# Kernel tuning notes

Measured on AMD Instinct MI355X. Metric: run time of the kernel, lower is better.

The kernel has to match this reference:

```python
import jax, jax.numpy as jnp
from jax import lax


D_MODEL = 1024
BATCH = 4
SEQ = 8192
DEPTH = 2

GRID_W = 64
CTX_LEN = 256
N_MIXERS = 2
NORM_EPS = 1e-6
ATTN_HEADS = 16
ATTN_KV_HEADS = 4
HEAD_DIM = D_MODEL // ATTN_HEADS
ATTN_GROUP = ATTN_HEADS // ATTN_KV_HEADS
Q_WIDTH = ATTN_HEADS * HEAD_DIM
KV_WIDTH = ATTN_KV_HEADS * HEAD_DIM
QKV_WIDTH = Q_WIDTH + 2 * KV_WIDTH
AXIS_DIM = HEAD_DIM // 2
ROPE_THETA = 10000.0
Q_BLOCK = 128
HGRN_WIDTH = D_MODEL
HGRN_EXPAND = 128
HGRN_HEADS = HGRN_WIDTH // HGRN_EXPAND
HGRN_DK = HGRN_EXPAND
HGRN_DV = HGRN_WIDTH // HGRN_HEADS
HGRN_CHUNK = 64
FFN_HIDDEN = ((8 * D_MODEL // 3 + 255) // 256) * 256
N_ATTN_LAYERS = (DEPTH + 1) // 2
N_HGRN_LAYERS = DEPTH // 2


def rms_norm(x, w):
    xf = x.astype(jnp.float32)
    y = xf * lax.rsqrt(jnp.mean(xf * xf, axis=-1, keepdims=True) + NORM_EPS)
    return (y * w.astype(jnp.float32)).astype(x.dtype)


def modulate(h, shift, scale):
    return h * (1.0 + scale) + shift


def axial_rope_tables(n_tokens):
    rows = n_tokens // GRID_W
    row_pos = jnp.repeat(jnp.arange(rows), GRID_W).astype(jnp.float32)
    col_pos = jnp.tile(jnp.arange(GRID_W), rows).astype(jnp.float32)
    inv_freq = ROPE_THETA ** (-(jnp.arange(AXIS_DIM // 2, dtype=jnp.float32) * 2.0 / AXIS_DIM))
    ang_r = row_pos[:, None] * inv_freq
    ang_c = col_pos[:, None] * inv_freq
    return (jnp.cos(ang_r), jnp.sin(ang_r), jnp.cos(ang_c), jnp.sin(ang_c))


def rotate_half(x, cos, sin):
    x1, x2 = jnp.split(x, 2, axis=-1)
    return jnp.concatenate([x1 * cos - x2 * sin, x2 * cos + x1 * sin], axis=-1)


def apply_axial_rope(x, rope):
    cos_r, sin_r, cos_c, sin_c = rope
    xf = x.astype(jnp.float32)
    xr, xc = jnp.split(xf, 2, axis=-1)
    out = jnp.concatenate([rotate_half(xr, cos_r, sin_r), rotate_half(xc, cos_c, sin_c)], axis=-1)
    return out.astype(x.dtype)


def gqa_attend(q, k, v):
    s = jnp.einsum('bkgqd,bksd->bkgqs', q, k, preferred_element_type=jnp.float32) * (HEAD_DIM ** -0.5)
    p = jax.nn.softmax(s, axis=-1).astype(v.dtype)
    return jnp.einsum('bkgqs,bksd->bkgqd', p, v)


def attention_mixer(h_lat, h_ctx, w_qkv, q_norm, k_norm, w_o, rope, with_ctx_out):
    b, n, _ = h_lat.shape
    m = h_ctx.shape[1]
    w_q, w_kv = w_qkv[:, :Q_WIDTH], w_qkv[:, Q_WIDTH:]

    def queries(h):
        t = h.shape[1]
        q = (h @ w_q).reshape(b, t, ATTN_KV_HEADS, ATTN_GROUP, HEAD_DIM).transpose(0, 2, 3, 1, 4)
        return rms_norm(q, q_norm)

    def keys_values(h):
        t = h.shape[1]
        k, v = jnp.split(h @ w_kv, 2, axis=-1)
        k = k.reshape(b, t, ATTN_KV_HEADS, HEAD_DIM).transpose(0, 2, 1, 3)
        v = v.reshape(b, t, ATTN_KV_HEADS, HEAD_DIM).transpose(0, 2, 1, 3)
        return rms_norm(k, k_norm), v

    q_l = apply_axial_rope(queries(h_lat), rope)
    k_l, v_l = keys_values(h_lat)
    k_l = apply_axial_rope(k_l, rope)
    k_c, v_c = keys_values(h_ctx)
    k_all = jnp.concatenate([k_c, k_l], axis=2)
    v_all = jnp.concatenate([v_c, v_l], axis=2)

    nb = n // Q_BLOCK
    q_blocks = q_l.reshape(b, ATTN_KV_HEADS, ATTN_GROUP, nb, Q_BLOCK, HEAD_DIM).transpose(3, 0, 1, 2, 4, 5)
    o_blocks = lax.map(lambda qb: gqa_attend(qb, k_all, v_all), q_blocks)
    o_l = o_blocks.transpose(1, 0, 4, 2, 3, 5).reshape(b, n, Q_WIDTH)
    y_l = o_l @ w_o
    if not with_ctx_out:
        return y_l, None
    o_c = gqa_attend(queries(h_ctx), k_c, v_c)
    y_c = o_c.transpose(0, 3, 1, 2, 4).reshape(b, m, Q_WIDTH) @ w_o
    return y_l, y_c


def hgrn2_chunk_scan(q, k, log_f, v, s0):
    b, h, n, dk = q.shape
    dv = v.shape[-1]
    nc = n // HGRN_CHUNK

    def to_chunks(a):
        return a.reshape(b, h, nc, HGRN_CHUNK, a.shape[-1]).transpose(2, 0, 1, 3, 4)

    mask = jnp.tril(jnp.ones((HGRN_CHUNK, HGRN_CHUNK), dtype=bool))[None, None, :, :, None]

    def step(state, inp):
        qc, kc, gc, vc = inp
        L = jnp.cumsum(gc, axis=2)
        o_inter = jnp.einsum('bhtk,bhkv->bhtv', qc * jnp.exp(L), state)
        diff = L[:, :, :, None, :] - L[:, :, None, :, :]
        decay = jnp.where(mask, jnp.exp(jnp.where(mask, diff, 0.0)), 0.0)
        a = jnp.einsum('bhtk,bhtsk,bhsk->bhts', qc, decay, kc)
        o_intra = jnp.einsum('bhts,bhsv->bhtv', a, vc)
        L_end = L[:, :, -1:, :]
        new_state = jnp.exp(L_end[:, :, 0, :])[..., None] * state + jnp.einsum(
            'bhsk,bhsv->bhkv', kc * jnp.exp(L_end - L), vc)
        return new_state, o_inter + o_intra

    s_final, o = lax.scan(step, s0, (to_chunks(q), to_chunks(k), to_chunks(log_f), to_chunks(v)))
    return o.transpose(1, 2, 0, 3, 4).reshape(b, h, n, dv), s_final


def hgrn2_final_state(k, log_f, v):
    L = jnp.cumsum(log_f, axis=2)
    return jnp.einsum('bhsk,bhsv->bhkv', k * jnp.exp(L[:, :, -1:, :] - L), v)


def hgrn2_mixer(h_lat, h_ctx, w_in, lb, out_norm, w_o, with_ctx_out):
    b = h_lat.shape[0]

    def heads(a):
        return a.reshape(b, a.shape[1], HGRN_HEADS, -1).transpose(0, 2, 1, 3).astype(jnp.float32)

    def gates(z):
        f = lb + (1.0 - lb) * jax.nn.sigmoid(z.astype(jnp.float32))
        return heads(jnp.log(f)), heads(1.0 - f)

    def recurrent_inputs(h):
        z_fw, z_bw, v = jnp.split(h @ w_in[:, 2 * HGRN_WIDTH:], 3, axis=-1)
        g_fw, k_fw = gates(z_fw)
        g_bw, k_bw = gates(z_bw)
        return g_fw, k_fw, g_bw, k_bw, heads(v)

    def query_gate(h):
        q, g = jnp.split(h @ w_in[:, :2 * HGRN_WIDTH], 2, axis=-1)
        return heads(q), g

    def flip(a):
        return jnp.flip(a, axis=2)

    def readout(o, g):
        t = o.shape[2]
        o = rms_norm(o.transpose(0, 2, 1, 3), out_norm.reshape(HGRN_HEADS, HGRN_DV))
        o = o * jax.nn.sigmoid(g.astype(jnp.float32)).reshape(b, t, HGRN_HEADS, HGRN_DV)
        return o.reshape(b, t, HGRN_WIDTH).astype(h_lat.dtype) @ w_o

    zeros = jnp.zeros((b, HGRN_HEADS, HGRN_DK, HGRN_DV), jnp.float32)
    gc_fw, kc_fw, gc_bw, kc_bw, vc = recurrent_inputs(h_ctx)
    y_c = None
    if with_ctx_out:
        qc, gate_c = query_gate(h_ctx)
        oc_fw, s_fw = hgrn2_chunk_scan(qc, kc_fw, gc_fw, vc, zeros)
        oc_bw, s_bw = hgrn2_chunk_scan(flip(qc), flip(kc_bw), flip(gc_bw), flip(vc), zeros)
        y_c = readout(oc_fw + flip(oc_bw), gate_c)
    else:
        s_fw = hgrn2_final_state(kc_fw, gc_fw, vc)
        s_bw = hgrn2_final_state(flip(kc_bw), flip(gc_bw), flip(vc))

    q, gate = query_gate(h_lat)
    g_fw, k_fw, g_bw, k_bw, v = recurrent_inputs(h_lat)
    o_fw, _ = hgrn2_chunk_scan(q, k_fw, g_fw, v, s_fw)
    o_bw, _ = hgrn2_chunk_scan(flip(q), flip(k_bw), flip(g_bw), flip(v), s_bw)
    return readout(o_fw + flip(o_bw), gate), y_c


def swiglu(h, w_in, w_out):
    a, u = jnp.split(h @ w_in, 2, axis=-1)
    return (jax.nn.silu(a) * u) @ w_out


def setup_inputs(seed: int = 0) -> dict:
    key = jax.random.key(seed)
    ks = jax.random.split(key, 19)
    D = D_MODEL

    def nrm(k, shape, scale):
        return jax.random.normal(k, shape, jnp.float32) * scale

    return {
        'x': nrm(ks[0], (BATCH, SEQ, D), 1.0),
        'c': nrm(ks[1], (BATCH, D), 1.0),
        'ctx': nrm(ks[2], (BATCH, CTX_LEN, D), 1.0),
        'c_ctx': nrm(ks[3], (D,), 1.0),
        'ada_w': nrm(ks[4], (DEPTH, D, 6 * D), 0.5 * D ** -0.5),
        'ada_b': nrm(ks[5], (DEPTH, 6 * D), 0.02),
        'norm_mix_w': 1.0 + nrm(ks[6], (DEPTH, D), 0.05),
        'norm_ffn_w': 1.0 + nrm(ks[7], (DEPTH, D), 0.05),
        'attn_w_qkv': nrm(ks[8], (N_ATTN_LAYERS, D, QKV_WIDTH), D ** -0.5),
        'attn_q_norm': 1.0 + nrm(ks[9], (N_ATTN_LAYERS, HEAD_DIM), 0.05),
        'attn_k_norm': 1.0 + nrm(ks[10], (N_ATTN_LAYERS, HEAD_DIM), 0.05),
        'attn_w_o': nrm(ks[11], (N_ATTN_LAYERS, Q_WIDTH, D), Q_WIDTH ** -0.5),
        'hgrn_w_in': nrm(ks[12], (N_HGRN_LAYERS, D, 5 * HGRN_WIDTH), D ** -0.5),
        'hgrn_lb_logits': nrm(ks[13], (DEPTH, HGRN_WIDTH), 0.5),
        'hgrn_out_norm': 1.0 + nrm(ks[14], (N_HGRN_LAYERS, HGRN_WIDTH), 0.05),
        'hgrn_w_o': nrm(ks[15], (N_HGRN_LAYERS, HGRN_WIDTH, D), HGRN_WIDTH ** -0.5),
        'ffn_w_in': nrm(ks[16], (DEPTH, D, 2 * FFN_HIDDEN), D ** -0.5),
        'ffn_w_out': nrm(ks[17], (DEPTH, FFN_HIDDEN, D), FFN_HIDDEN ** -0.5),
        'final_norm_w': 1.0 + nrm(ks[18], (D,), 0.05),
    }


def reference(x, c, ctx, c_ctx, ada_w, ada_b, norm_mix_w, norm_ffn_w, attn_w_qkv, attn_q_norm,
              attn_k_norm, attn_w_o, hgrn_w_in, hgrn_lb_logits, hgrn_out_norm, hgrn_w_o,
              ffn_w_in, ffn_w_out, final_norm_w):
    n = x.shape[1]
    rope = axial_rope_tables(n)
    p = jax.nn.softmax(hgrn_lb_logits.astype(jnp.float32), axis=0)
    lower_bounds = jnp.cumsum(p, axis=0) - p[0:1]

    h, hc = x, ctx
    for i in range(DEPTH):
        last = i == DEPTH - 1
        mod_l = (jax.nn.silu(c) @ ada_w[i] + ada_b[i])[:, None, :]
        mod_c = (jax.nn.silu(c_ctx) @ ada_w[i] + ada_b[i])[None, None, :]
        sh1_l, sc1_l, gt1_l, sh2_l, sc2_l, gt2_l = jnp.split(mod_l, 6, axis=-1)
        sh1_c, sc1_c, gt1_c, sh2_c, sc2_c, gt2_c = jnp.split(mod_c, 6, axis=-1)

        hn_l = modulate(rms_norm(h, norm_mix_w[i]), sh1_l, sc1_l)
        hn_c = modulate(rms_norm(hc, norm_mix_w[i]), sh1_c, sc1_c)
        if i % N_MIXERS == 0:
            j = i // N_MIXERS
            y_l, y_c = attention_mixer(hn_l, hn_c, attn_w_qkv[j], attn_q_norm[j], attn_k_norm[j],
                                       attn_w_o[j], rope, not last)
        else:
            j = i // N_MIXERS
            y_l, y_c = hgrn2_mixer(hn_l, hn_c, hgrn_w_in[j], lower_bounds[i], hgrn_out_norm[j],
                                   hgrn_w_o[j], not last)

        h = h + gt1_l * y_l
        h = h + gt2_l * swiglu(modulate(rms_norm(h, norm_ffn_w[i]), sh2_l, sc2_l), ffn_w_in[i], ffn_w_out[i])
        if not last:
            hc = hc + gt1_c * y_c
            hc = hc + gt2_c * swiglu(modulate(rms_norm(hc, norm_ffn_w[i]), sh2_c, sc2_c),
                                     ffn_w_in[i], ffn_w_out[i])
    return rms_norm(h, final_norm_w)
```

## Files before the change

kernel.hip:

```cpp
#include <hip/hip_cooperative_groups.h>
namespace cg = cooperative_groups;
#include <hip/hip_runtime.h>
#include <cstdio>
#include <cstdint>
namespace pg8 {
#define PG8_LAS __attribute__((address_space(3)))
typedef unsigned short bf16_t;
typedef short bf16x8 __attribute__((ext_vector_type(8)));
typedef float f32x4 __attribute__((ext_vector_type(4)));
typedef unsigned u32x4 __attribute__((ext_vector_type(4)));
constexpr int BM = 256, BK = 64, HALF = 128, HTB = HALF * BK * 2  , STAGE_BYTES = 8 * HTB, NXCD = 8, WGM = 8;

__host__ __device__ __forceinline__ int lds_byte(int r, int c) { const int st = (r >> 4) * 2 + (c >> 5), rr = r & 15, cc = c & 31, ob = rr * 64 + cc * 2; return st * 1024 + (ob ^ (((ob >> 9) & 1) << 5)); }
__host__ __device__ __forceinline__ void stage_rc(int b, int& R, int& C) { const int st = b / 1024, sb = b % 1024, swz = sb ^ (((sb >> 9) & 1) << 5); R = (st >> 1) * 16 + swz / 64; C = (st & 1) * 32 + (swz % 64) / 2; }
__host__ __device__ __forceinline__ int perm32(int rho) { const int n = rho >> 4, i = rho & 15; return 8 * (i >> 2) + 4 * n + (i & 3); }

struct Unit { int pm, pn; };
struct Gemm { const bf16_t* A; const bf16_t* Bt; int M, N, K; };

struct StaticOrder {
    int nM, nN, nwg, G, c;
    __host__ __device__ void init(int M, int N, int G_, int c_) { nM = M / BM; nN = N / BM; nwg = nM * nN; G = G_; c = c_; }
    __host__ __device__ bool next(int i, Unit& u) const {
        const long L = (long)i * G + c; if (L >= nwg) return false;
// ... 57 lines not shown
#pragma unroll
                            for (int j = 0; j < 4; ++j) { const float rev = __builtin_amdgcn_fractf((float)pos * ifr[j]); c[j] = __builtin_amdgcn_cosf(rev); s[j] = __builtin_amdgcn_sinf(rev); }
                            const f32x4 x1 = x[bj][0], x2 = x[bj][1];
                            x[bj][0] = x1 * c - x2 * s; x[bj][1] = x2 * c + x1 * s;
                        }
                    }
#pragma unroll
                    for (int bj = 0; bj < 2; ++bj)
#pragma unroll
                        for (int n = 0; n < 2; ++n) x[bj][n] = x[bj][n] * osc;
                }
                bf16_t* dst;
                if (pn < 4) dst = Q + (size_t)r * 1024 + pn * 256 + 64 * wc;
                else { const size_t kr = (size_t)b * KVROWS + (lat ? 256 + t : t); dst = (isk ? Kall : Vall) + kr * 256 + 64 * wc; }
#pragma unroll
                for (int bj = 0; bj < 2; ++bj)
#pragma unroll
                    for (int n = 0; n < 2; ++n) { u32x2 p; p.x = cvt_pk_bf16(x[bj][n][0], x[bj][n][1]); p.y = cvt_pk_bf16(x[bj][n][2], x[bj][n][3]); *(u32x2*)(dst + 32 * bj + 16 * n + 4 * fq) = p; }
                asm volatile("" ::: "memory");
            }
    }
};

struct EpiResid {
    static constexpr bool PERM = true, AFTER_DRAIN = false;
    const float* base_lat; const float* base_ctx; float* out_lat; float* out_ctx; const float* gate;
    __device__ __forceinline__ void operator()(const f32x4 (&acc)[2][2][4][2], const Unit& u, int wr, int wc, int fr, int fq) const {
        const int rowt = u.pm * BM; const bool lat = rowt < NLAT; const int vec = lat ? (rowt >> 13) : 4;
        const float* bp = lat ? base_lat + (size_t)rowt * 1024 : base_ctx + (size_t)(rowt - NLAT) * 1024;
        float* op = lat ? out_lat + (size_t)rowt * 1024 : out_ctx + (size_t)(rowt - NLAT) * 1024;
        const int col0 = u.pn * BM + wc * 32 + 8 * fq;
#pragma unroll
        for (int bj = 0; bj < 2; ++bj) {
            const int cc = col0 + bj * HALF;
            const f32x4 g0 = *(const f32x4*)(gate + vec * 6144 + cc), g1 = *(const f32x4*)(gate + vec * 6144 + cc + 4);
#pragma unroll
            for (int ai = 0; ai < 2; ++ai)
#pragma unroll
                for (int m = 0; m < 4; ++m) { const size_t off = (size_t)(ai * HALF + wr * 64 + m * 16 + fr) * 1024 + cc;
                    const f32x4 hn0 = *(const f32x4*)(bp + off) + g0 * acc[ai][bj][m][0], hn1 = *(const f32x4*)(bp + off + 4) + g1 * acc[ai][bj][m][1];
                    *(f32x4*)(op + off) = hn0; *(f32x4*)(op + off + 4) = hn1; }
            asm volatile("" ::: "memory");
        }
    }
};

struct EpiResidFinal {
    static constexpr bool PERM = true, AFTER_DRAIN = false;
    const float* base; float* out; const float* gate; float* SS; unsigned* cnt; const float* fw; PG8_LAS float* red;
    __device__ __forceinline__ void operator()(const f32x4 (&acc)[2][2][4][2], const Unit& u, int wr, int wc, int fr, int fq) const {
        const int rowt = u.pm * BM, vec = rowt >> 13;
        const float* bp = base + (size_t)rowt * 1024; float* op = out + (size_t)rowt * 1024;
        const int col0 = u.pn * BM + wc * 32 + 8 * fq;
        float ss[8];
#pragma unroll
        for (int q = 0; q < 8; ++q) ss[q] = 0.f;
#pragma unroll
        for (int bj = 0; bj < 2; ++bj) {
            const int cc = col0 + bj * HALF;
            const f32x4 g0 = *(const f32x4*)(gate + vec * 6144 + cc), g1 = *(const f32x4*)(gate + vec * 6144 + cc + 4);
#pragma unroll
            for (int ai = 0; ai < 2; ++ai)
#pragma unroll
                for (int m = 0; m < 4; ++m) { const size_t off = (size_t)(ai * HALF + wr * 64 + m * 16 + fr) * 1024 + cc;
                    const f32x4 hn0 = *(const f32x4*)(bp + off) + g0 * acc[ai][bj][m][0], hn1 = *(const f32x4*)(bp + off + 4) + g1 * acc[ai][bj][m][1];
                    *(f32x4*)(op + off) = hn0; *(f32x4*)(op + off + 4) = hn1;
                    ss[ai * 4 + m] += ((hn0[0] * hn0[0] + hn0[1] * hn0[1]) + (hn0[2] * hn0[2] + hn0[3] * hn0[3])) + ((hn1[0] * hn1[0] + hn1[1] * hn1[1]) + (hn1[2] * hn1[2] + hn1[3] * hn1[3])); }
            asm volatile("" ::: "memory");
        }
#pragma unroll
        for (int q = 0; q < 8; ++q) { float s = ss[q]; s += __shfl_xor(s, 16); s += __shfl_xor(s, 32);
            if (fq == 0) red[((q >> 2) * HALF + wr * 64 + (q & 3) * 16 + fr) * 4 + wc] = s; }
        asm volatile("s_waitcnt lgkmcnt(0)" ::: "memory"); __builtin_amdgcn_s_barrier(); asm volatile("" ::: "memory");
        const int lane = fq * 16 + fr;
        if (lane < 32) { const int row = (wr * 4 + wc) * 32 + lane; const f32x4 p = *(const PG8_LAS f32x4*)(red + row * 4); atomicAdd(SS + rowt + row, (p[0] + p[1]) + (p[2] + p[3])); }
        asm volatile("s_waitcnt vmcnt(0)" ::: "memory"); __builtin_amdgcn_s_barrier(); asm volatile("" ::: "memory");
        if (threadIdx.x == 0) __hip_atomic_fetch_add(cnt + u.pm, 1u, __ATOMIC_RELAXED, __HIP_MEMORY_SCOPE_AGENT);
        { unsigned sp = 0; while ((unsigned)__builtin_amdgcn_readfirstlane(__hip_atomic_load(cnt + u.pm, __ATOMIC_RELAXED, __HIP_MEMORY_SCOPE_AGENT)) < 4u) { __builtin_amdgcn_s_sleep(2); if (++sp > (1u << 22)) break; } }
        asm volatile("" ::: "memory");
#pragma unroll
        for (int q = 0; q < 8; ++q) { const unsigned b = __hip_atomic_load((const unsigned*)SS + rowt + (q >> 2) * HALF + wr * 64 + (q & 3) * 16 + fr, __ATOMIC_RELAXED, __HIP_MEMORY_SCOPE_AGENT);
            ss[q] = rsqrtf(__builtin_bit_cast(float, b) * (1.0f / 1024.0f) + 1e-6f); }
#pragma unroll
        for (int bj = 0; bj < 2; ++bj) {
            const int cc = col0 + bj * HALF;
            const f32x4 w0 = *(const f32x4*)(fw + cc), w1 = *(const f32x4*)(fw + cc + 4);
#pragma unroll
            for (int ai = 0; ai < 2; ++ai)
#pragma unroll
                for (int m = 0; m < 4; ++m) { const size_t off = (size_t)(ai * HALF + wr * 64 + m * 16 + fr) * 1024 + cc;
                    const f32x4 hn0 = *(const f32x4*)(op + off), hn1 = *(const f32x4*)(op + off + 4);
                    *(f32x4*)(op + off) = hn0 * ss[ai * 4 + m] * w0; *(f32x4*)(op + off + 4) = hn1 * ss[ai * 4 + m] * w1; }
            asm volatile("" ::: "memory");
        }
    }
};

struct EpiResidN {
    static constexpr bool PERM = true, AFTER_DRAIN = false;
    const float* base_lat; const float* base_ctx; float* out_lat; float* out_ctx; const float* gate;
    bf16_t* XNr; float* SS; const float* nw; const float* sc;
    PG8_LAS float* red;
    __device__ __forceinline__ void operator()(const f32x4 (&acc)[2][2][4][2], const Unit& u, int wr, int wc, int fr, int fq) const {
        const int rowt = u.pm * BM; const bool lat = rowt < NLAT; const int vec = lat ? (rowt >> 13) : 4;
        const float* bp = lat ? base_lat + (size_t)rowt * 1024 : base_ctx + (size_t)(rowt - NLAT) * 1024;
        float* op = lat ? out_lat + (size_t)rowt * 1024 : out_ctx + (size_t)(rowt - NLAT) * 1024;
        const int col0 = u.pn * BM + wc * 32 + 8 * fq;
        float ss[8];
#pragma unroll
        for (int q = 0; q < 8; ++q) ss[q] = 0.f;
#pragma unroll
        for (int bj = 0; bj < 2; ++bj) {
            const int cc = col0 + bj * HALF;
            const f32x4 g0 = *(const f32x4*)(gate + vec * 6144 + cc), g1 = *(const f32x4*)(gate + vec * 6144 + cc + 4);
            const f32x4 gm0 = *(const f32x4*)(nw + cc) * (*(const f32x4*)(sc + vec * 6144 + cc) + 1.0f), gm1 = *(const f32x4*)(nw + cc + 4) * (*(const f32x4*)(sc + vec * 6144 + cc + 4) + 1.0f);
#pragma unroll
            for (int ai = 0; ai < 2; ++ai)
#pragma unroll
                for (int m = 0; m < 4; ++m) { const int rl = ai * HALF + wr * 64 + m * 16 + fr; const size_t off = (size_t)rl * 1024 + cc;
                    const f32x4 hn0 = *(const f32x4*)(bp + off) + g0 * acc[ai][bj][m][0], hn1 = *(const f32x4*)(bp + off + 4) + g1 * acc[ai][bj][m][1];
                    *(f32x4*)(op + off) = hn0; *(f32x4*)(op + off + 4) = hn1;
                    ss[ai * 4 + m] += ((hn0[0] * hn0[0] + hn0[1] * hn0[1]) + (hn0[2] * hn0[2] + hn0[3] * hn0[3])) + ((hn1[0] * hn1[0] + hn1[1] * hn1[1]) + (hn1[2] * hn1[2] + hn1[3] * hn1[3]));
                    const f32x4 y0 = hn0 * gm0, y1 = hn1 * gm1; u32x4 p; p.x = cvt_pk_bf16(y0[0], y0[1]); p.y = cvt_pk_bf16(y0[2], y0[3]); p.z = cvt_pk_bf16(y1[0], y1[1]); p.w = cvt_pk_bf16(y1[2], y1[3]);
                    *(u32x4*)(XNr + (size_t)rowt * 1024 + off) = p; }
            asm volatile("" ::: "memory");
        }
#pragma unroll
        for (int q = 0; q < 8; ++q) { float s = ss[q]; s += __shfl_xor(s, 16); s += __shfl_xor(s, 32);
            if (fq == 0) red[((q >> 2) * HALF + wr * 64 + (q & 3) * 16 + fr) * 4 + wc] = s; }
        asm volatile("s_waitcnt lgkmcnt(0)" ::: "memory"); __builtin_amdgcn_s_barrier(); asm volatile("" ::: "memory");
        const int lane = fq * 16 + fr;
        if (lane < 32) { const int row = (wr * 4 + wc) * 32 + lane; const f32x4 p = *(const PG8_LAS f32x4*)(red + row * 4); atomicAdd(SS + rowt + row, (p[0] + p[1]) + (p[2] + p[3])); }
    }
};

__device__ __forceinline__ float silu_f(float a) { return a * __builtin_amdgcn_rcpf(1.0f + __expf(-a)); }
struct EpiSwiGLU {
    static constexpr bool PERM = true, AFTER_DRAIN = false;
    bf16_t* O; const float* SS; const float* shw;
    __device__ __forceinline__ void operator()(const f32x4 (&acc)[2][2][4][2], const Unit& u, int wr, int wc, int fr, int fq) const {
        const int row0 = u.pm * BM + wr * 64 + fr, hc0 = u.pn * HALF + wc * 32 + 8 * fq;
        const int vec = (u.pm * BM < NLAT) ? ((u.pm * BM) >> 13) : 4;
        f32x4 sa0 = {0.f, 0.f, 0.f, 0.f}, sa1 = sa0, su0 = sa0, su1 = sa0;
        if (SS) { const float* sp = shw + vec * 5632 + u.pn * BM + wc * 32 + 8 * fq; sa0 = *(const f32x4*)sp; sa1 = *(const f32x4*)(sp + 4); su0 = *(const f32x4*)(sp + HALF); su1 = *(const f32x4*)(sp + HALF + 4); }
        float rs8[8];
#pragma unroll
        for (int q = 0; q < 8; ++q) rs8[q] = SS ? SS[row0 + (q >> 2) * HALF + (q & 3) * 16] : 0.f;
// ... 429 lines not shown
    asm volatile("s_waitcnt lgkmcnt(0)":::"memory");
    #pragma unroll
    for(int i=0;i<4;++i){const int row=i*8+(lane>>3),ch=lane&7; const u32x4 v=*(const u32x4*)(stg+row*64+ch*8); ATTN_STORE16(Ow+(long)row*QP+ch*8,v);} }
  asm volatile("s_waitcnt lgkmcnt(0)\n\ts_barrier":::"memory");
  #undef DMA_K
  #undef DMA_V
  #undef CMASK
  #undef START
  #undef RESC
  #undef ROT
}
constexpr int ATTN_LDS_BYTES=LDS_BYTES;
#undef SBAR
#undef WAIT_BAR
}
constexpr int NWAVES = 8;
constexpr int NLAT = 32768, NCTX = 1024, MALL = NLAT + NCTX, DM = 1024, SEQ = 8192, CTXL = 256, KVROWS = 8448, FFH = 2816;
constexpr size_t MiB = 1u << 20;
constexpr size_t WS_MOD = 0, WS_ROPE = 256 * 1024, WS_BAR = 280 * 1024, WS_SS = 296 * 1024, WS_SHW = 51 * MiB + 512 * 1024;
constexpr size_t WS_XN2 = 304 * MiB;
constexpr size_t WS_WQKV = 1 * MiB, WS_WO = 4 * MiB, WS_F1A = 6 * MiB, WS_F2A = 17 * MiB, WS_HIN = 23 * MiB, WS_HO = 33 * MiB, WS_F1B = 35 * MiB, WS_F2B = 46 * MiB, WS_HCTX = 52 * MiB, WS_XN = 56 * MiB;
constexpr size_t WS_U = 1 * MiB, WS_D = 18 * MiB;
constexpr size_t WS_QO = 122 * MiB, WS_K = 188 * MiB, WS_V = 205 * MiB, WS_HID0 = 122 * MiB;
constexpr size_t WS_HQ = 122 * MiB, WS_HG = 186 * MiB, WS_HV = 250 * MiB, WS_LFW = 314 * MiB, WS_LBW = 378 * MiB, WS_OFW = 442 * MiB, WS_OBW = 56 * MiB, WS_OG = 122 * MiB, WS_HID1 = 186 * MiB;
constexpr size_t WS_HVC = 506 * MiB, WS_LFWC = 508 * MiB, WS_LBWC = 510 * MiB;
constexpr size_t WS_END = 512 * MiB;
static_assert(WS_HQ == pg8::OFF_HQ && WS_HG == pg8::OFF_HG && WS_HV == pg8::OFF_HV && WS_LFW == pg8::OFF_LFW && WS_LBW == pg8::OFF_LBW && WS_HVC == pg8::OFF_HVC && WS_LFWC == pg8::OFF_LFWC && WS_LBWC == pg8::OFF_LBWC, "EpiHgrnIn offsets");
constexpr size_t F1_ELEMS = (size_t)2 * FFH * DM, F2_ELEMS = (size_t)DM * FFH;
constexpr int RING_BYTES = 131072, LDS_BYTES = 147456;

#define LAS __attribute__((address_space(3)))
typedef unsigned short bf16;
typedef unsigned v4u __attribute__((ext_vector_type(4)));
typedef unsigned v2u __attribute__((ext_vector_type(2)));
typedef float f32x4 __attribute__((ext_vector_type(4)));
typedef float f32x16 __attribute__((ext_vector_type(16)));
typedef short bf16x8 __attribute__((ext_vector_type(8)));
typedef float f32x2_t __attribute__((ext_vector_type(2)));
typedef __bf16 bf16x2_t __attribute__((ext_vector_type(2)));
__device__ __forceinline__ unsigned pk2(float lo, float hi) { f32x2_t v = {lo, hi}; bf16x2_t b = __builtin_convertvector(v, bf16x2_t); return __builtin_bit_cast(unsigned, b); }
__device__ __forceinline__ unsigned short f2bf(float f) { return (unsigned short)(pk2(f, 0.f) & 0xffffu); }
__device__ __forceinline__ float bf2f(unsigned short h) { return __builtin_bit_cast(float, (unsigned)h << 16); }
__device__ __forceinline__ float h2f(unsigned short h) { return (float)__builtin_bit_cast(_Float16, h); }
__device__ __forceinline__ float wave_sum(float v) {
#pragma unroll
    for (int o = 1; o < 64; o <<= 1) v += __shfl_xor(v, o);
    return v;
// ... 435 lines not shown
typedef __attribute__((address_space(4))) Args KArgs;
__device__ __forceinline__ int fresh_v(int t) { asm volatile("" : "+v"(t)); return t; }
__device__ __forceinline__ int fresh_s(int t) { asm volatile("" : "+s"(t)); return t; }
__global__ void __launch_bounds__(NWAVES * 64, 2) mk_fwd(Args args) {
    extern __shared__ __attribute__((aligned(16))) unsigned char lds_raw[];
    LAS unsigned char* lds = (LAS unsigned char*)lds_raw;
    cg::grid_group grid = cg::this_grid();
#define PHASE_IDS() const int tid = fresh_v((int)threadIdx.x), lane = tid & 63, wave = __builtin_amdgcn_readfirstlane(tid >> 6); (void)lane; (void)wave; \
    const int G = fresh_s((int)gridDim.x), bx = fresh_s((int)blockIdx.x); const int vcu = (G % 8 == 0) ? (bx % 8) * (G / 8) + bx / 8 : bx; (void)vcu; \
    const int gw = vcu * NWAVES + wave, NGW = G * NWAVES; (void)gw; (void)NGW; \
    const KArgs* ap = (const KArgs*)__builtin_amdgcn_kernarg_segment_ptr(); asm volatile("" : "+s"(ap)); unsigned char* ws = ap->ws; (void)ws
#define IN(k) (ap->in[k])
#define MOD ((float*)(ws + WS_MOD))
#define ROPEC ((float*)(ws + WS_ROPE))
#define ROPES (ROPEC + 128 * 16)
#define Wqkv_t ((bf16*)(ws + WS_WQKV))
#define Wo_t ((bf16*)(ws + WS_WO))
#define Hin_t ((bf16*)(ws + WS_HIN))
#define Ho_t ((bf16*)(ws + WS_HO))
#define F1A_t ((bf16*)(ws + WS_F1A))
#define F2A_t ((bf16*)(ws + WS_F2A))
#define F1B_t ((bf16*)(ws + WS_F1B))
#define F2B_t ((bf16*)(ws + WS_F2B))
#define HCTX ((float*)(ws + WS_HCTX))
#define XN ((bf16*)(ws + WS_XN))
#define QO ((bf16*)(ws + WS_QO))
#define KB ((bf16*)(ws + WS_K))
#define VB ((bf16*)(ws + WS_V))
#define MOD1 (MOD + 5 * 6144)
#define SS0 ((float*)(ws + WS_SS))
#define SS1 (SS0 + MALL)
#define SS2 (SS1 + MALL)
#define SS3 (SS2 + MALL)
#define SHW0 ((float*)(ws + WS_SHW))
#define SHW1 (SHW0 + 5 * 5632)
#define SHW2 (SHW1 + 5 * 5120)
    if (args.ws == nullptr) grid.sync();
    volatile LAS unsigned* bst = (volatile LAS unsigned*)(lds + LDS_BYTES - 16);
    if (threadIdx.x == 0) { bst[0] = 0u; bst[1] = 0u; }
    __syncthreads();
    const XcdBarrier bar = xcd_barrier_post((unsigned*)(args.ws + WS_BAR), bst);
    {
        PHASE_IDS();
        for (int i = (bx * NWAVES * 64) + tid; i < 4 * MALL; i += G * NWAVES * 64) SS0[i] = 0.f;
        LAS float* sl = (LAS float*)(lds + 73728);
        for (int i = tid; i < 5 * 1024; i += NWAVES * 64) { const float v = i < 4096 ? (ap->in[1])[i] : (ap->in[3])[i - 4096]; sl[i] = v / (1.0f + __expf(-v)); }
        __syncthreads();
// ... 90 lines not shown
            const attn_body::bf16* Vh = (const attn_body::bf16*)VB + (size_t)b * KVROWS * 256 + kvh * 64;
            attn_body::attn_unit<8>(Qu, Kh, Vh, (attn_body::bf16*)XN + (Qu - (const attn_body::bf16*)QO), 132, (char*)lds_raw);
        }
        if (G != 256) for (int u = bx; u < 2048; u += G) {
            const int combo = u >> 7, idx = u & 127, b = combo >> 2, kvh = combo & 3, hq = idx >> 5, qb = idx & 31, h = kvh * 4 + hq;
            const attn_body::bf16* Qu = (const attn_body::bf16*)QO + ((size_t)b * SEQ + qb * 256) * 1024 + h * 64;
            const attn_body::bf16* Kh = (const attn_body::bf16*)KB + (size_t)b * KVROWS * 256 + kvh * 64;
            const attn_body::bf16* Vh = (const attn_body::bf16*)VB + (size_t)b * KVROWS * 256 + kvh * 64;
            attn_body::attn_unit<8>(Qu, Kh, Vh, (attn_body::bf16*)XN + (Qu - (const attn_body::bf16*)QO), 132, (char*)lds_raw);
        }
        for (int u = bx; u < 64; u += G) {
            const int b = u >> 4, h = u & 15, kvh = h >> 2;
            const attn_body::bf16* Qu = (const attn_body::bf16*)QO + ((size_t)NLAT + b * CTXL) * 1024 + h * 64;
            const attn_body::bf16* Kh = (const attn_body::bf16*)KB + (size_t)b * KVROWS * 256 + kvh * 64;
            const attn_body::bf16* Vh = (const attn_body::bf16*)VB + (size_t)b * KVROWS * 256 + kvh * 64;
            attn_body::attn_unit<8>(Qu, Kh, Vh, (attn_body::bf16*)XN + (Qu - (const attn_body::bf16*)QO), 4, (char*)lds_raw);
        }
    }
    xcd_barrier(bar);
    {
        PHASE_IDS();
        const int Mrows = (G == 256) ? NLAT : MALL;
        pg8::Gemm g{XN, Wo_t, Mrows, 1024, 1024}; pg8::StaticOrder S; S.init(Mrows, 1024, G, bx);
        pg8::EpiResidN E{(ap->in[0]), (ap->in[2]), (ap->out), HCTX, MOD + 2 * 1024, (bf16*)(ws + WS_XN2), SS0, (ap->in[7]), MOD + 4 * 1024, (LAS float*)(lds + 139264)};
        pg8::gemm_phase<pg8::EpiResidN, pg8::StaticOrder, PG8_ALIGN, PG8_SP2>(lds, g, S, E);
    }
    xcd_barrier(bar);
    {
        PHASE_IDS();
        pg8::EpiSwiGLU E{(bf16*)(ws + WS_HID0), SS0, SHW0};
        pg8::Gemm g{(const bf16*)(ws + WS_XN2), F1A_t, MALL, 5632, 1024};
        if (G == 256) {
            unsigned* cntW = (unsigned*)(ws + WS_BAR) + XCD_BAR_WORDS + 64; unsigned* cntU = cntW + 64; unsigned* cntD = cntW + 128;
            if (bx < 240) {
                const int x = bx & 7, idx = bx >> 3; const bool hasW = (x == 0 && idx < 16), hasH = idx < 6;
                if (hasW) {
                    pg8::Gemm gw_{XN, Wo_t, MALL, 1024, 1024}; pg8::OneUnit Sw{128 + (idx >> 2), idx & 3, cntW};
                    pg8::EpiResidN Ew{(ap->in[0]), (ap->in[2]), (ap->out), HCTX, MOD + 2 * 1024, (bf16*)(ws + WS_XN2), SS0, (ap->in[7]), MOD + 4 * 1024, (LAS float*)(lds + 139264)};
                    pg8::gemm_phase<pg8::EpiResidN, pg8::OneUnit, PG8_ALIGN, PG8_SP2>(lds, gw_, Sw, Ew);
                }
                pg8::UpOrder S{bx, hasW ? 1 : 0, hasH ? 11 : 12, cntW, cntU};
                pg8::gemm_phase<pg8::EpiSwiGLU, pg8::UpOrder, PG8_ALIGN, PG8_SP2>(lds, g, S, E);
                if (hasH) {
                    pg8::wave_wait_count(cntD, 16u); __syncthreads();
                    const int hidx = x * 6 + idx;
                    pg8::Gemm gh{XN, Hin_t, MALL, 5120, 1024}; pg8::OneUnit Sh{128 + hidx / 12, 8 + hidx % 12, nullptr};
                    pg8::EpiHgrnIn Eh{ws, (ap->in[13]), SS1, SHW1};
                    pg8::gemm_phase<pg8::EpiHgrnIn, pg8::OneUnit, PG8_ALIGN, PG8_SP2>(lds, gh, Sh, Eh);
                }
            } else {
                const int d = bx - 240;
                { pg8::UpOrderD S{d, 0, 3}; pg8::gemm_phase<pg8::EpiSwiGLU, pg8::UpOrderD, PG8_ALIGN, PG8_SP2>(lds, g, S, E); }
                pg8::wave_wait_count(cntU, 88u); __syncthreads();
                {
                    pg8::Gemm g2{(const bf16*)(ws + WS_HID0), F2A_t, MALL, 1024, FFH}; pg8::OneUnit S2{128 + (d >> 2), d & 3, cntD};
                    pg8::EpiResidN E2{(ap->out), HCTX, (ap->out), HCTX, MOD + 5 * 1024, XN, SS1, (ap->in[6]) + 1024, MOD1 + 1 * 1024, (LAS float*)(lds + 139264)};
                    pg8::gemm_phase<pg8::EpiResidN, pg8::OneUnit, PG8_ALIGN, PG8_SP2>(lds, g2, S2, E2);
                }
                { pg8::UpOrderD S{d, 3, 6}; pg8::gemm_phase<pg8::EpiSwiGLU, pg8::UpOrderD, PG8_ALIGN, PG8_SP2>(lds, g, S, E); }
            }
        } else {
            pg8::StaticOrder S; S.init(MALL, 5632, G, bx);
            pg8::gemm_phase<pg8::EpiSwiGLU, pg8::StaticOrder, PG8_ALIGN, PG8_SP2>(lds, g, S, E);
        }
    }
    xcd_barrier(bar);
    {
        PHASE_IDS();
        const int Mrows = (G == 256) ? NLAT : MALL;
        pg8::Gemm g{(const bf16*)(ws + WS_HID0), F2A_t, Mrows, 1024, FFH}; pg8::StaticOrder S; S.init(Mrows, 1024, G, bx);
        pg8::EpiResidN E{(ap->out), HCTX, (ap->out), HCTX, MOD + 5 * 1024, XN, SS1, (ap->in[6]) + 1024, MOD1 + 1 * 1024, (LAS float*)(lds + 139264)};
        pg8::gemm_phase<pg8::EpiResidN, pg8::StaticOrder, PG8_ALIGN, PG8_SP2>(lds, g, S, E);
    }
    xcd_barrier(bar);
    {
        PHASE_IDS();
        const int Mrows = (G == 256) ? NLAT : MALL;
        pg8::Gemm g{XN, Hin_t, Mrows, 5120, 1024}; pg8::StaticOrder S; S.init(Mrows, 5120, G, bx);
        pg8::EpiHgrnIn E{ws, (ap->in[13]), SS1, SHW1};
        pg8::gemm_phase<pg8::EpiHgrnIn, pg8::StaticOrder, PG8_ALIGN, PG8_SP2>(lds, g, S, E);
    }
    xcd_barrier(bar);
    { PHASE_IDS();
    for (int item = bx; item < 256; item += G)
        hgrn_scan_item<0>(lds, item, (const bf16*)(ws + WS_HQ), (const bf16*)(ws + WS_HV), (const bf16*)(ws + WS_LFW), (const bf16*)(ws + WS_LBW), (const bf16*)(ws + WS_HVC), (const bf16*)(ws + WS_LFWC), (const bf16*)(ws + WS_LBWC), (bf16*)(ws + WS_OFW), (bf16*)(ws + WS_OBW), (float*)(ws + WS_U), (float*)(ws + WS_D)); }
    xcd_barrier(bar);
    { PHASE_IDS();
    for (int item = bx; item < 256; item += G)
        hgrn_scan_item<1>(lds, item, (const bf16*)(ws + WS_HQ), (const bf16*)(ws + WS_HV), (const bf16*)(ws + WS_LFW), (const bf16*)(ws + WS_LBW), (const bf16*)(ws + WS_HVC), (const bf16*)(ws + WS_LFWC), (const bf16*)(ws + WS_LBWC), (bf16*)(ws + WS_OFW), (bf16*)(ws + WS_OBW), (float*)(ws + WS_U), (float*)(ws + WS_D)); }
    xcd_barrier(bar);
    { PHASE_IDS(); hgrn_combine(gw, NGW, lane, (const bf16*)(ws + WS_OFW), (const bf16*)(ws + WS_OBW), (const bf16*)(ws + WS_HG), (ap->in[14]), (bf16*)(ws + WS_OG)); }
    xcd_barrier(bar);
    {
        PHASE_IDS();
        pg8::Gemm g{(const bf16*)(ws + WS_OG), Ho_t, NLAT, 1024, 1024}; pg8::StaticOrder S; S.init(NLAT, 1024, G, bx);
        pg8::EpiResidN E{(ap->out), HCTX, (ap->out), HCTX, MOD1 + 2 * 1024, XN, SS2, (ap->in[7]) + 1024, MOD1 + 4 * 1024, (LAS float*)(lds + 139264)};
        pg8::gemm_phase<pg8::EpiResidN, pg8::StaticOrder, PG8_ALIGN, PG8_SP2>(lds, g, S, E);
    }
    xcd_barrier(bar);
    {
        PHASE_IDS();
        pg8::Gemm g{XN, F1B_t, NLAT, 5632, 1024}; pg8::StaticOrder S; S.init(NLAT, 5632, G, bx);
        pg8::EpiSwiGLU E{(bf16*)(ws + WS_HID1), SS2, SHW2};
        pg8::gemm_phase<pg8::EpiSwiGLU, pg8::StaticOrder, PG8_ALIGN, PG8_SP2>(lds, g, S, E);
    }
    xcd_barrier(bar);
    {
        PHASE_IDS();
        pg8::Gemm g{(const bf16*)(ws + WS_HID1), F2B_t, NLAT, 1024, FFH}; pg8::StaticOrder S; S.init(NLAT, 1024, G, bx);
        if (G == 256) {
            pg8::EpiResidFinal E{(ap->out), (ap->out), MOD1 + 5 * 1024, SS3, (unsigned*)(ws + WS_BAR) + XCD_BAR_WORDS + 256, (ap->in[18]), (LAS float*)(lds + 139264)};
            pg8::gemm_phase<pg8::EpiResidFinal, pg8::StaticOrder, PG8_ALIGN, PG8_SP2>(lds, g, S, E);
        } else {
            pg8::EpiResid E{(ap->out), HCTX, (ap->out), HCTX, MOD1 + 5 * 1024};
            pg8::gemm_phase<pg8::EpiResid, pg8::StaticOrder, PG8_ALIGN, PG8_SP2>(lds, g, S, E);
        }
    }
    if (gridDim.x != 256) {
        xcd_barrier(bar);
        { PHASE_IDS(); final_norm_rows(gw, NGW, lane, (ap->out), (ap->in[18])); }
    }
}


extern "C" void kernel_launch(void* const* d_in, const int* in_sizes, int n_in, void* d_out, int out_size, void* d_ws, size_t ws_size, hipStream_t stream) {
    static int grid = 0;
    if (grid == 0) {
        if (n_in != 19 || out_size != NLAT * DM || ws_size < WS_END) { fprintf(stderr, "kernel_launch: unexpected shapes: n_in %d out %d ws %zu\n", n_in, out_size, ws_size); grid = -1; return; }
        int dev = 0, cus = 0, per_cu = 0;
        if (hipGetDevice(&dev) != hipSuccess || hipDeviceGetAttribute(&cus, hipDeviceAttributeMultiprocessorCount, dev) != hipSuccess) { grid = -1; return; }
        if (hipFuncSetAttribute((const void*)mk_fwd, hipFuncAttributeMaxDynamicSharedMemorySize, LDS_BYTES) != hipSuccess) { fprintf(stderr, "kernel_launch: hipFuncSetAttribute failed\n"); grid = -1; return; }
        if (hipOccupancyMaxActiveBlocksPerMultiprocessor(&per_cu, (const void*)mk_fwd, NWAVES * 64, LDS_BYTES) != hipSuccess || per_cu < 1) { fprintf(stderr, "kernel_launch: occupancy query says %d\n", per_cu); per_cu = 1; }
        (void)hipGetLastError();
        grid = cus;
    }
    if (grid < 0) return;
    if (hipMemsetAsync((char*)d_ws + WS_BAR, 0, (XCD_BAR_WORDS + 512) * 4, stream) != hipSuccess) { fprintf(stderr, "kernel_launch: memset of the barrier words failed\n"); return; }
// ... 8 lines not shown
```

Measured before the change: 3.508 ms.

## Store intermediate residual stream in bf16 and reuse output buffer for scan scratch

```diff
diff --git a/kernel.hip b/kernel.hip
--- a/kernel.hip
+++ b/kernel.hip
@@ -103,13 +103,17 @@
     }
 };
 
+__device__ __forceinline__ void bf8_to_f32(const u32x4 w, f32x4& lo, f32x4& hi) {
+    lo = (f32x4){__builtin_bit_cast(float, w.x << 16), __builtin_bit_cast(float, w.x & 0xffff0000u), __builtin_bit_cast(float, w.y << 16), __builtin_bit_cast(float, w.y & 0xffff0000u)};
+    hi = (f32x4){__builtin_bit_cast(float, w.z << 16), __builtin_bit_cast(float, w.z & 0xffff0000u), __builtin_bit_cast(float, w.w << 16), __builtin_bit_cast(float, w.w & 0xffff0000u)};
+}
+__device__ __forceinline__ u32x4 f32_to_bf8(const f32x4 lo, const f32x4 hi) { u32x4 p; p.x = cvt_pk_bf16(lo[0], lo[1]); p.y = cvt_pk_bf16(lo[2], lo[3]); p.z = cvt_pk_bf16(hi[0], hi[1]); p.w = cvt_pk_bf16(hi[2], hi[3]); return p; }
 struct EpiResid {
     static constexpr bool PERM = true, AFTER_DRAIN = false;
-    const float* base_lat; const float* base_ctx; float* out_lat; float* out_ctx; const float* gate;
+    const bf16_t* base; float* out; const float* gate;
     __device__ __forceinline__ void operator()(const f32x4 (&acc)[2][2][4][2], const Unit& u, int wr, int wc, int fr, int fq) const {
-        const int rowt = u.pm * BM; const bool lat = rowt < NLAT; const int vec = lat ? (rowt >> 13) : 4;
-        const float* bp = lat ? base_lat + (size_t)rowt * 1024 : base_ctx + (size_t)(rowt - NLAT) * 1024;
-        float* op = lat ? out_lat + (size_t)rowt * 1024 : out_ctx + (size_t)(rowt - NLAT) * 1024;
+        const int rowt = u.pm * BM, vec = rowt >> 13;
+        const bf16_t* bp = base + (size_t)rowt * 1024; float* op = out + (size_t)rowt * 1024;
         const int col0 = u.pn * BM + wc * 32 + 8 * fq;
 #pragma unroll
         for (int bj = 0; bj < 2; ++bj) {
@@ -119,8 +123,8 @@
             for (int ai = 0; ai < 2; ++ai)
 #pragma unroll
                 for (int m = 0; m < 4; ++m) { const size_t off = (size_t)(ai * HALF + wr * 64 + m * 16 + fr) * 1024 + cc;
-                    const f32x4 hn0 = *(const f32x4*)(bp + off) + g0 * acc[ai][bj][m][0], hn1 = *(const f32x4*)(bp + off + 4) + g1 * acc[ai][bj][m][1];
-                    *(f32x4*)(op + off) = hn0; *(f32x4*)(op + off + 4) = hn1; }
+                    f32x4 b0, b1; bf8_to_f32(*(const u32x4*)(bp + off), b0, b1);
+                    *(f32x4*)(op + off) = b0 + g0 * acc[ai][bj][m][0]; *(f32x4*)(op + off + 4) = b1 + g1 * acc[ai][bj][m][1]; }
             asm volatile("" ::: "memory");
         }
     }
@@ -128,10 +132,11 @@
 
 struct EpiResidFinal {
     static constexpr bool PERM = true, AFTER_DRAIN = false;
-    const float* base; float* out; const float* gate; float* SS; unsigned* cnt; const float* fw; PG8_LAS float* red;
-    __device__ __forceinline__ void operator()(const f32x4 (&acc)[2][2][4][2], const Unit& u, int wr, int wc, int fr, int fq) const {
+    const bf16_t* base; float* out; const float* gate; float* SS; unsigned* cnt; const float* fw; PG8_LAS float* red;
+    __device__ __forceinline__ void operator()(const f32x4 (&acc)[2][2][4][2], const Unit& u, int wr, int wc, int fr_, int fq_) const {
+        int fr = fr_, fq = fq_; asm volatile("" : "+v"(fr), "+v"(fq));
         const int rowt = u.pm * BM, vec = rowt >> 13;
-        const float* bp = base + (size_t)rowt * 1024; float* op = out + (size_t)rowt * 1024;
+        const bf16_t* bp = base + (size_t)rowt * 1024; float* op = out + (size_t)rowt * 1024;
         const int col0 = u.pn * BM + wc * 32 + 8 * fq;
         float ss[8];
 #pragma unroll
@@ -144,7 +149,8 @@
             for (int ai = 0; ai < 2; ++ai)
 #pragma unroll
                 for (int m = 0; m < 4; ++m) { const size_t off = (size_t)(ai * HALF + wr * 64 + m * 16 + fr) * 1024 + cc;
-                    const f32x4 hn0 = *(const f32x4*)(bp + off) + g0 * acc[ai][bj][m][0], hn1 = *(const f32x4*)(bp + off + 4) + g1 * acc[ai][bj][m][1];
+                    f32x4 b0, b1; bf8_to_f32(*(const u32x4*)(bp + off), b0, b1);
+                    const f32x4 hn0 = b0 + g0 * acc[ai][bj][m][0], hn1 = b1 + g1 * acc[ai][bj][m][1];
                     *(f32x4*)(op + off) = hn0; *(f32x4*)(op + off + 4) = hn1;
                     ss[ai * 4 + m] += ((hn0[0] * hn0[0] + hn0[1] * hn0[1]) + (hn0[2] * hn0[2] + hn0[3] * hn0[3])) + ((hn1[0] * hn1[0] + hn1[1] * hn1[1]) + (hn1[2] * hn1[2] + hn1[3] * hn1[3])); }
             asm volatile("" ::: "memory");
@@ -177,15 +183,17 @@
     }
 };
 
-struct EpiResidN {
+template <bool BASE_F32> struct EpiResidN {
     static constexpr bool PERM = true, AFTER_DRAIN = false;
-    const float* base_lat; const float* base_ctx; float* out_lat; float* out_ctx; const float* gate;
+    const void* base_lat; const void* base_ctx; bf16_t* out_lat; bf16_t* out_ctx; const float* gate;
     bf16_t* XNr; float* SS; const float* nw; const float* sc;
     PG8_LAS float* red;
-    __device__ __forceinline__ void operator()(const f32x4 (&acc)[2][2][4][2], const Unit& u, int wr, int wc, int fr, int fq) const {
+    __device__ __forceinline__ void operator()(const f32x4 (&acc)[2][2][4][2], const Unit& u, int wr, int wc, int fr_, int fq_) const {
+        int fr = fr_, fq = fq_; asm volatile("" : "+v"(fr), "+v"(fq));
         const int rowt = u.pm * BM; const bool lat = rowt < NLAT; const int vec = lat ? (rowt >> 13) : 4;
-        const float* bp = lat ? base_lat + (size_t)rowt * 1024 : base_ctx + (size_t)(rowt - NLAT) * 1024;
-        float* op = lat ? out_lat + (size_t)rowt * 1024 : out_ctx + (size_t)(rowt - NLAT) * 1024;
+        const size_t rbase = (size_t)(lat ? rowt : rowt - NLAT) * 1024;
+        const float* bpf = (const float*)(lat ? base_lat : base_ctx) + rbase; const bf16_t* bph = (const bf16_t*)(lat ? base_lat : base_ctx) + rbase;
+        bf16_t* op = (lat ? out_lat : out_ctx) + rbase;
         const int col0 = u.pn * BM + wc * 32 + 8 * fq;
         float ss[8];
 #pragma unroll
@@ -199,11 +207,12 @@
             for (int ai = 0; ai < 2; ++ai)
 #pragma unroll
                 for (int m = 0; m < 4; ++m) { const int rl = ai * HALF + wr * 64 + m * 16 + fr; const size_t off = (size_t)rl * 1024 + cc;
-                    const f32x4 hn0 = *(const f32x4*)(bp + off) + g0 * acc[ai][bj][m][0], hn1 = *(const f32x4*)(bp + off + 4) + g1 * acc[ai][bj][m][1];
-                    *(f32x4*)(op + off) = hn0; *(f32x4*)(op + off + 4) = hn1;
+                    f32x4 b0, b1;
+                    if (BASE_F32) { b0 = *(const f32x4*)(bpf + off); b1 = *(const f32x4*)(bpf + off + 4); } else bf8_to_f32(*(const u32x4*)(bph + off), b0, b1);
+                    const f32x4 hn0 = b0 + g0 * acc[ai][bj][m][0], hn1 = b1 + g1 * acc[ai][bj][m][1];
+                    *(u32x4*)(op + off) = f32_to_bf8(hn0, hn1);
                     ss[ai * 4 + m] += ((hn0[0] * hn0[0] + hn0[1] * hn0[1]) + (hn0[2] * hn0[2] + hn0[3] * hn0[3])) + ((hn1[0] * hn1[0] + hn1[1] * hn1[1]) + (hn1[2] * hn1[2] + hn1[3] * hn1[3]));
-                    const f32x4 y0 = hn0 * gm0, y1 = hn1 * gm1; u32x4 p; p.x = cvt_pk_bf16(y0[0], y0[1]); p.y = cvt_pk_bf16(y0[2], y0[3]); p.z = cvt_pk_bf16(y1[0], y1[1]); p.w = cvt_pk_bf16(y1[2], y1[3]);
-                    *(u32x4*)(XNr + (size_t)rowt * 1024 + off) = p; }
+                    *(u32x4*)(XNr + (size_t)rowt * 1024 + off) = f32_to_bf8(hn0 * gm0, hn1 * gm1); }
             asm volatile("" ::: "memory");
         }
 #pragma unroll
@@ -679,7 +688,7 @@
 constexpr size_t WS_WQKV = 1 * MiB, WS_WO = 4 * MiB, WS_F1A = 6 * MiB, WS_F2A = 17 * MiB, WS_HIN = 23 * MiB, WS_HO = 33 * MiB, WS_F1B = 35 * MiB, WS_F2B = 46 * MiB, WS_HCTX = 52 * MiB, WS_XN = 56 * MiB;
 constexpr size_t WS_U = 1 * MiB, WS_D = 18 * MiB;
 constexpr size_t WS_QO = 122 * MiB, WS_K = 188 * MiB, WS_V = 205 * MiB, WS_HID0 = 122 * MiB;
-constexpr size_t WS_HQ = 122 * MiB, WS_HG = 186 * MiB, WS_HV = 250 * MiB, WS_LFW = 314 * MiB, WS_LBW = 378 * MiB, WS_OFW = 442 * MiB, WS_OBW = 56 * MiB, WS_OG = 122 * MiB, WS_HID1 = 186 * MiB;
+constexpr size_t WS_HQ = 122 * MiB, WS_HG = 186 * MiB, WS_HV = 250 * MiB, WS_LFW = 314 * MiB, WS_LBW = 378 * MiB, WS_HB = 442 * MiB, WS_OBW = 56 * MiB, WS_OG = 122 * MiB, WS_HID1 = 186 * MiB;
 constexpr size_t WS_HVC = 506 * MiB, WS_LFWC = 508 * MiB, WS_LBWC = 510 * MiB;
 constexpr size_t WS_END = 512 * MiB;
 static_assert(WS_HQ == pg8::OFF_HQ && WS_HG == pg8::OFF_HG && WS_HV == pg8::OFF_HV && WS_LFW == pg8::OFF_LFW && WS_LBW == pg8::OFF_LBW && WS_HVC == pg8::OFF_HVC && WS_LFWC == pg8::OFF_LFWC && WS_LBWC == pg8::OFF_LBWC, "EpiHgrnIn offsets");
@@ -1161,7 +1170,9 @@
 #define F2A_t ((bf16*)(ws + WS_F2A))
 #define F1B_t ((bf16*)(ws + WS_F1B))
 #define F2B_t ((bf16*)(ws + WS_F2B))
-#define HCTX ((float*)(ws + WS_HCTX))
+#define HCTX ((bf16*)(ws + WS_HCTX))
+#define HB ((bf16*)(ws + WS_HB))
+#define OFWP ((bf16*)(ap->out))
 #define XN ((bf16*)(ws + WS_XN))
 #define QO ((bf16*)(ws + WS_QO))
 #define KB ((bf16*)(ws + WS_K))
@@ -1298,8 +1309,8 @@
         PHASE_IDS();
         const int Mrows = (G == 256) ? NLAT : MALL;
         pg8::Gemm g{XN, Wo_t, Mrows, 1024, 1024}; pg8::StaticOrder S; S.init(Mrows, 1024, G, bx);
-        pg8::EpiResidN E{(ap->in[0]), (ap->in[2]), (ap->out), HCTX, MOD + 2 * 1024, (bf16*)(ws + WS_XN2), SS0, (ap->in[7]), MOD + 4 * 1024, (LAS float*)(lds + 139264)};
-        pg8::gemm_phase<pg8::EpiResidN, pg8::StaticOrder, PG8_ALIGN, PG8_SP2>(lds, g, S, E);
+        pg8::EpiResidN<true> E{(ap->in[0]), (ap->in[2]), HB, HCTX, MOD + 2 * 1024, (bf16*)(ws + WS_XN2), SS0, (ap->in[7]), MOD + 4 * 1024, (LAS float*)(lds + 139264)};
+        pg8::gemm_phase<pg8::EpiResidN<true>, pg8::StaticOrder, PG8_ALIGN, PG8_SP2>(lds, g, S, E);
     }
     xcd_barrier(bar);
     {
@@ -1312,8 +1323,8 @@
                 const int x = bx & 7, idx = bx >> 3; const bool hasW = (x == 0 && idx < 16), hasH = idx < 6;
                 if (hasW) {
                     pg8::Gemm gw_{XN, Wo_t, MALL, 1024, 1024}; pg8::OneUnit Sw{128 + (idx >> 2), idx & 3, cntW};
-                    pg8::EpiResidN Ew{(ap->in[0]), (ap->in[2]), (ap->out), HCTX, MOD + 2 * 1024, (bf16*)(ws + WS_XN2), SS0, (ap->in[7]), MOD + 4 * 1024, (LAS float*)(lds + 139264)};
-                    pg8::gemm_phase<pg8::EpiResidN, pg8::OneUnit, PG8_ALIGN, PG8_SP2>(lds, gw_, Sw, Ew);
+                    pg8::EpiResidN<true> Ew{(ap->in[0]), (ap->in[2]), HB, HCTX, MOD + 2 * 1024, (bf16*)(ws + WS_XN2), SS0, (ap->in[7]), MOD + 4 * 1024, (LAS float*)(lds + 139264)};
+                    pg8::gemm_phase<pg8::EpiResidN<true>, pg8::OneUnit, PG8_ALIGN, PG8_SP2>(lds, gw_, Sw, Ew);
                 }
                 pg8::UpOrder S{bx, hasW ? 1 : 0, hasH ? 11 : 12, cntW, cntU};
                 pg8::gemm_phase<pg8::EpiSwiGLU, pg8::UpOrder, PG8_ALIGN, PG8_SP2>(lds, g, S, E);
@@ -1330,8 +1341,8 @@
                 pg8::wave_wait_count(cntU, 88u); __syncthreads();
                 {
                     pg8::Gemm g2{(const bf16*)(ws + WS_HID0), F2A_t, MALL, 1024, FFH}; pg8::OneUnit S2{128 + (d >> 2), d & 3, cntD};
-                    pg8::EpiResidN E2{(ap->out), HCTX, (ap->out), HCTX, MOD + 5 * 1024, XN, SS1, (ap->in[6]) + 1024, MOD1 + 1 * 1024, (LAS float*)(lds + 139264)};
-                    pg8::gemm_phase<pg8::EpiResidN, pg8::OneUnit, PG8_ALIGN, PG8_SP2>(lds, g2, S2, E2);
+                    pg8::EpiResidN<false> E2{HB, HCTX, HB, HCTX, MOD + 5 * 1024, XN, SS1, (ap->in[6]) + 1024, MOD1 + 1 * 1024, (LAS float*)(lds + 139264)};
+                    pg8::gemm_phase<pg8::EpiResidN<false>, pg8::OneUnit, PG8_ALIGN, PG8_SP2>(lds, g2, S2, E2);
                 }
                 { pg8::UpOrderD S{d, 3, 6}; pg8::gemm_phase<pg8::EpiSwiGLU, pg8::UpOrderD, PG8_ALIGN, PG8_SP2>(lds, g, S, E); }
             }
@@ -1345,8 +1356,8 @@
         PHASE_IDS();
         const int Mrows = (G == 256) ? NLAT : MALL;
         pg8::Gemm g{(const bf16*)(ws + WS_HID0), F2A_t, Mrows, 1024, FFH}; pg8::StaticOrder S; S.init(Mrows, 1024, G, bx);
-        pg8::EpiResidN E{(ap->out), HCTX, (ap->out), HCTX, MOD + 5 * 1024, XN, SS1, (ap->in[6]) + 1024, MOD1 + 1 * 1024, (LAS float*)(lds + 139264)};
-        pg8::gemm_phase<pg8::EpiResidN, pg8::StaticOrder, PG8_ALIGN, PG8_SP2>(lds, g, S, E);
+        pg8::EpiResidN<false> E{HB, HCTX, HB, HCTX, MOD + 5 * 1024, XN, SS1, (ap->in[6]) + 1024, MOD1 + 1 * 1024, (LAS float*)(lds + 139264)};
+        pg8::gemm_phase<pg8::EpiResidN<false>, pg8::StaticOrder, PG8_ALIGN, PG8_SP2>(lds, g, S, E);
     }
     xcd_barrier(bar);
     {
@@ -1359,19 +1370,19 @@
     xcd_barrier(bar);
     { PHASE_IDS();
     for (int item = bx; item < 256; item += G)
-        hgrn_scan_item<0>(lds, item, (const bf16*)(ws + WS_HQ), (const bf16*)(ws + WS_HV), (const bf16*)(ws + WS_LFW), (const bf16*)(ws + WS_LBW), (const bf16*)(ws + WS_HVC), (const bf16*)(ws + WS_LFWC), (const bf16*)(ws + WS_LBWC), (bf16*)(ws + WS_OFW), (bf16*)(ws + WS_OBW), (float*)(ws + WS_U), (float*)(ws + WS_D)); }
+        hgrn_scan_item<0>(lds, item, (const bf16*)(ws + WS_HQ), (const bf16*)(ws + WS_HV), (const bf16*)(ws + WS_LFW), (const bf16*)(ws + WS_LBW), (const bf16*)(ws + WS_HVC), (const bf16*)(ws + WS_LFWC), (const bf16*)(ws + WS_LBWC), OFWP, (bf16*)(ws + WS_OBW), (float*)(ws + WS_U), (float*)(ws + WS_D)); }
     xcd_barrier(bar);
     { PHASE_IDS();
     for (int item = bx; item < 256; item += G)
-        hgrn_scan_item<1>(lds, item, (const bf16*)(ws + WS_HQ), (const bf16*)(ws + WS_HV), (const bf16*)(ws + WS_LFW), (const bf16*)(ws + WS_LBW), (const bf16*)(ws + WS_HVC), (const bf16*)(ws + WS_LFWC), (const bf16*)(ws + WS_LBWC), (bf16*)(ws + WS_OFW), (bf16*)(ws + WS_OBW), (float*)(ws + WS_U), (float*)(ws + WS_D)); }
+        hgrn_scan_item<1>(lds, item, (const bf16*)(ws + WS_HQ), (const bf16*)(ws + WS_HV), (const bf16*)(ws + WS_LFW), (const bf16*)(ws + WS_LBW), (const bf16*)(ws + WS_HVC), (const bf16*)(ws + WS_LFWC), (const bf16*)(ws + WS_LBWC), OFWP, (bf16*)(ws + WS_OBW), (float*)(ws + WS_U), (float*)(ws + WS_D)); }
     xcd_barrier(bar);
-    { PHASE_IDS(); hgrn_combine(gw, NGW, lane, (const bf16*)(ws + WS_OFW), (const bf16*)(ws + WS_OBW), (const bf16*)(ws + WS_HG), (ap->in[14]), (bf16*)(ws + WS_OG)); }
+    { PHASE_IDS(); hgrn_combine(gw, NGW, lane, (const bf16*)OFWP, (const bf16*)(ws + WS_OBW), (const bf16*)(ws + WS_HG), (ap->in[14]), (bf16*)(ws + WS_OG)); }
     xcd_barrier(bar);
     {
         PHASE_IDS();
         pg8::Gemm g{(const bf16*)(ws + WS_OG), Ho_t, NLAT, 1024, 1024}; pg8::StaticOrder S; S.init(NLAT, 1024, G, bx);
-        pg8::EpiResidN E{(ap->out), HCTX, (ap->out), HCTX, MOD1 + 2 * 1024, XN, SS2, (ap->in[7]) + 1024, MOD1 + 4 * 1024, (LAS float*)(lds + 139264)};
-        pg8::gemm_phase<pg8::EpiResidN, pg8::StaticOrder, PG8_ALIGN, PG8_SP2>(lds, g, S, E);
+        pg8::EpiResidN<false> E{HB, HCTX, HB, HCTX, MOD1 + 2 * 1024, XN, SS2, (ap->in[7]) + 1024, MOD1 + 4 * 1024, (LAS float*)(lds + 139264)};
+        pg8::gemm_phase<pg8::EpiResidN<false>, pg8::StaticOrder, PG8_ALIGN, PG8_SP2>(lds, g, S, E);
     }
     xcd_barrier(bar);
     {
@@ -1385,10 +1396,10 @@
         PHASE_IDS();
         pg8::Gemm g{(const bf16*)(ws + WS_HID1), F2B_t, NLAT, 1024, FFH}; pg8::StaticOrder S; S.init(NLAT, 1024, G, bx);
         if (G == 256) {
-            pg8::EpiResidFinal E{(ap->out), (ap->out), MOD1 + 5 * 1024, SS3, (unsigned*)(ws + WS_BAR) + XCD_BAR_WORDS + 256, (ap->in[18]), (LAS float*)(lds + 139264)};
+            pg8::EpiResidFinal E{HB, (ap->out), MOD1 + 5 * 1024, SS3, (unsigned*)(ws + WS_BAR) + XCD_BAR_WORDS + 256, (ap->in[18]), (LAS float*)(lds + 139264)};
             pg8::gemm_phase<pg8::EpiResidFinal, pg8::StaticOrder, PG8_ALIGN, PG8_SP2>(lds, g, S, E);
         } else {
-            pg8::EpiResid E{(ap->out), HCTX, (ap->out), HCTX, MOD1 + 5 * 1024};
+            pg8::EpiResid E{HB, (ap->out), MOD1 + 5 * 1024};
             pg8::gemm_phase<pg8::EpiResid, pg8::StaticOrder, PG8_ALIGN, PG8_SP2>(lds, g, S, E);
         }
     }
```

New measurement: 3.459 ms. About the same (-1.4%).
